# Kernel optimization log

Measured on AMD Instinct MI355X. Metric: run time of the kernel, lower is better.

The kernel has to match this reference:

```python
import jax, jax.numpy as jnp
from jax import lax

D_MODEL = 1024
BATCH = 8
SEQ = 2048
DEPTH = 2

GRID_W = 64
CTX_LEN = 256
D_MIX = D_MODEL

A_HEADS = 6
A_HEAD_DIM = 64
A_WIDTH = A_HEADS * A_HEAD_DIM
DECAY_LORA = 64
ICL_LORA = 64
GATE_LORA = 128
LOG_DECAY_SCALE = 0.606531
GN_EPS = A_HEAD_DIM * 1e-5

B_HEADS = 6
QK_NOPE = 64
QK_ROPE = 32
V_HEAD = 64
B_WIDTH = B_HEADS * V_HEAD
Q_LORA = 768
KV_LORA = 256
ROPE_BASE = 10000.0
Q_BLOCK = 128
ATTN_SCALE = (QK_NOPE + QK_ROPE) ** -0.5

C_WIDTH = D_MIX - A_WIDTH - B_WIDTH
CONV_W = 3

D_FF = -(-8 * D_MODEL // (3 * 256)) * 256

A_IN = 3 * A_WIDTH + DECAY_LORA + ICL_LORA + GATE_LORA
B_IN = Q_LORA + KV_LORA + QK_ROPE
C_IN = 3 * C_WIDTH
P_IN = A_IN + B_IN + C_IN
EPS = 1e-6


def rms_norm(x, g):
    xf = x.astype(jnp.float32)
    y = xf * lax.rsqrt(jnp.mean(xf * xf, axis=-1, keepdims=True) + EPS)
    return (y * g.astype(jnp.float32)).astype(x.dtype)


def shift_prev(u):
    return jnp.pad(u, ((0, 0), (1, 0), (0, 0)))[:, :-1]


def shift_next(u):
    return jnp.pad(u, ((0, 0), (0, 1), (0, 0)))[:, 1:]


def adaln_params(cond, ada_w, ada_b):
    return jnp.split(jax.nn.silu(cond) @ ada_w + ada_b, 6, axis=-1)


def modulated_norm(x, g, shift, scale):
    return rms_norm(x, g) * (1 + scale) + shift


def axial_rope_tables(rows, dtype):
    r_pos, c_pos = jnp.meshgrid(jnp.arange(rows, dtype=jnp.float32),
                                jnp.arange(GRID_W, dtype=jnp.float32), indexing='ij')
    axis_dim = QK_ROPE // 2
    inv_freq = 1.0 / (ROPE_BASE ** (jnp.arange(0, axis_dim, 2, dtype=jnp.float32) / axis_dim))
    ang_r = r_pos.reshape(-1)[:, None] * inv_freq
    ang_c = c_pos.reshape(-1)[:, None] * inv_freq
    return tuple(t.astype(dtype) for t in (jnp.cos(ang_r), jnp.sin(ang_r), jnp.cos(ang_c), jnp.sin(ang_c)))


def rope_axis(x, cos, sin):
    half = x.shape[-1] // 2
    x1, x2 = x[..., :half], x[..., half:]
    return jnp.concatenate([x1 * cos - x2 * sin, x2 * cos + x1 * sin], axis=-1)


def rope_2d(x, tabs):
    cos_r, sin_r, cos_c, sin_c = tabs
    half = QK_ROPE // 2
    return jnp.concatenate([rope_axis(x[..., :half], cos_r, sin_r),
                            rope_axis(x[..., half:], cos_c, sin_c)], axis=-1)


def wkv7_scan(r, w, k, v, a_vec, b_vec, reverse):
    bsz, _, h, n = r.shape
    xs = tuple(jnp.moveaxis(t.astype(jnp.float32), 1, 0) for t in (r, w, k, v, a_vec, b_vec))

    def step(s, inp):
        r_t, w_t, k_t, v_t, a_t, b_t = inp
        sa = jnp.einsum('bhvk,bhk->bhv', s, a_t)
        s = (s * w_t[:, :, None, :] + sa[..., :, None] * b_t[:, :, None, :]
             + v_t[..., :, None] * k_t[:, :, None, :])
        return s, jnp.einsum('bhvk,bhk->bhv', s, r_t)

    s0 = jnp.zeros((bsz, h, n, n), jnp.float32)
    _, y = lax.scan(step, s0, xs, reverse=reverse)
    return jnp.moveaxis(y, 0, 1)


def rwkv7_group(p_ctx, p_lat, tshift_mu, decay_w0, decay_up, icl_a0, icl_up, gate_up,
                k_k, k_a, r_k, lnx_g, lnx_b):
    n_ctx = p_ctx.shape[1]

    def token_shift(p):
        return p + tshift_mu[0] * (shift_prev(p) - p) + tshift_mu[1] * (shift_next(p) - p)

    p = jnp.concatenate([token_shift(p_ctx), token_shift(p_lat)], axis=1)
    bsz, t_all = p.shape[:2]

    def heads(u):
        return u.reshape(bsz, t_all, A_HEADS, A_HEAD_DIM)

    o1, o2, o3 = A_WIDTH, 2 * A_WIDTH, 3 * A_WIDTH
    o4 = o3 + DECAY_LORA
    o5 = o4 + ICL_LORA
    r, k, v = p[..., :o1], p[..., o1:o2], p[..., o2:o3]
    w_lo, a_lo, g_lo = p[..., o3:o4], p[..., o4:o5], p[..., o5:]
    kk = heads(k * k_k).astype(jnp.float32)
    kk = kk * lax.rsqrt(jnp.sum(kk * kk, axis=-1, keepdims=True) + 1e-12)
    rh, vh = heads(r), heads(v)

    def direction(d):
        w = jnp.exp(-LOG_DECAY_SCALE * jax.nn.sigmoid(
            (decay_w0[d] + jnp.tanh(w_lo) @ decay_up[d]).astype(jnp.float32)))
        a = jax.nn.sigmoid((icl_a0[d] + a_lo @ icl_up[d]).astype(jnp.float32))
        k_d = k * (1 + (a.astype(k.dtype) - 1) * k_a)
        return heads(w), heads(k_d), -kk, kk * heads(a)

    w_f, k_f, a_f, b_f = direction(0)
    y_f = wkv7_scan(rh, w_f, k_f, vh, a_f, b_f, reverse=False)

    def to_bwd(u):
        return jnp.concatenate([u[:, n_ctx:], u[:, :n_ctx]], axis=1)

    def from_bwd(u):
        n_lat = t_all - n_ctx
        return jnp.concatenate([u[:, n_lat:], u[:, :n_lat]], axis=1)

    w_b, k_b, a_b, b_b = direction(1)
    y_b = from_bwd(wkv7_scan(*(to_bwd(u) for u in (rh, w_b, k_b, vh, a_b, b_b)), reverse=True))

    y = y_f + y_b
    mu = jnp.mean(y, axis=-1, keepdims=True)
    var = jnp.mean(jnp.square(y - mu), axis=-1, keepdims=True)
    y = ((y - mu) * lax.rsqrt(var + GN_EPS)).reshape(bsz, t_all, A_WIDTH) * lnx_g + lnx_b
    bonus = (jnp.sum(rh * (k_f + k_b) * r_k, axis=-1, keepdims=True) * vh).reshape(bsz, t_all, A_WIDTH)
    gate = jax.nn.sigmoid(g_lo) @ gate_up
    out = (y.astype(p.dtype) + bonus) * gate
    return out[:, :n_ctx], out[:, n_ctx:]


def mla_attend(q_n, q_r, k_n, k_r, v):
    s = jnp.einsum('bqhd,bkhd->bhqk', q_n, k_n) + jnp.einsum('bqhr,bkr->bhqk', q_r, k_r)
    p = jax.nn.softmax(s.astype(jnp.float32) * ATTN_SCALE, axis=-1).astype(v.dtype)
    return jnp.einsum('bhqk,bkhd->bqhd', p, v)


def mla_group(p_lat, p_ctx, q_norm_g, kv_norm_g, w_uq, w_ukv, q_nope_g, k_nope_g, q_rope_g, k_rope_g,
              rope_tabs, need_ctx):
    def queries(p):
        bsz, t = p.shape[:2]
        q = (rms_norm(p[..., :Q_LORA], q_norm_g) @ w_uq).reshape(bsz, t, B_HEADS, QK_NOPE + QK_ROPE)
        return rms_norm(q[..., :QK_NOPE], q_nope_g), rms_norm(q[..., QK_NOPE:], q_rope_g)

    def keys_values(p):
        bsz, t = p.shape[:2]
        kv = (rms_norm(p[..., Q_LORA:Q_LORA + KV_LORA], kv_norm_g) @ w_ukv).reshape(
            bsz, t, B_HEADS, QK_NOPE + V_HEAD)
        k_r = rms_norm(p[..., Q_LORA + KV_LORA:], k_rope_g)
        return rms_norm(kv[..., :QK_NOPE], k_nope_g), k_r, kv[..., QK_NOPE:]

    bsz, n = p_lat.shape[:2]
    n_ctx = p_ctx.shape[1]
    q_n, q_r = queries(p_lat)
    q_r = rope_2d(q_r, tuple(t[:, None, :] for t in rope_tabs))
    k_n, k_r, v = keys_values(p_lat)
    k_r = rope_2d(k_r, rope_tabs)
    kc_n, kc_r, vc = keys_values(p_ctx)
    k_all_n = jnp.concatenate([k_n, kc_n], axis=1)
    k_all_r = jnp.concatenate([k_r, kc_r], axis=1)
    v_all = jnp.concatenate([v, vc], axis=1)

    nb = n // Q_BLOCK

    def blocks(t):
        return jnp.swapaxes(t.reshape((bsz, nb, Q_BLOCK) + t.shape[2:]), 0, 1)

    out = lax.map(lambda qs: mla_attend(qs[0], qs[1], k_all_n, k_all_r, v_all), (blocks(q_n), blocks(q_r)))
    y_lat = jnp.swapaxes(out, 0, 1).reshape(bsz, n, B_WIDTH)
    y_ctx = None
    if need_ctx:
        qc_n, qc_r = queries(p_ctx)
        y_ctx = mla_attend(qc_n, qc_r, kc_n, kc_r, vc).reshape(bsz, n_ctx, B_WIDTH)
    return y_lat, y_ctx


def short_conv_group(p, conv_w):
    b_gate, c_gate, h = p[..., :C_WIDTH], p[..., C_WIDTH:2 * C_WIDTH], p[..., 2 * C_WIDTH:]
    u = c_gate * h
    conv = conv_w[0] * shift_prev(u) + conv_w[1] * u + conv_w[2] * shift_next(u)
    return b_gate * conv


def swiglu(h, w_in, w_out):
    gate, up = jnp.split(h @ w_in, 2, axis=-1)
    return (jax.nn.silu(gate) * up) @ w_out


def setup_inputs(seed: int = 0) -> dict:
    key = jax.random.key(seed)
    ks = iter(jax.random.split(key, 40))
    f32 = jnp.float32

    def nrm(shape, scale):
        return jax.random.normal(next(ks), shape, f32) * scale

    def gain(shape):
        return 1.0 + nrm(shape, 0.02)

    return {
        'x': nrm((BATCH, SEQ, D_MODEL), 1.0),
        'c': nrm((BATCH, D_MODEL), 1.0),
        'ctx': nrm((BATCH, CTX_LEN, D_MODEL), 1.0),
        'c_ctx': nrm((D_MODEL,), 1.0),
        'ada_w': nrm((DEPTH, D_MODEL, 6 * D_MODEL), 0.5 * D_MODEL ** -0.5),
        'ada_b': nrm((DEPTH, 6 * D_MODEL), 0.02),
        'norm1_g': gain((DEPTH, D_MODEL)),
        'norm2_g': gain((DEPTH, D_MODEL)),
        'w_in': nrm((DEPTH, D_MODEL, P_IN), D_MODEL ** -0.5),
        'tshift_mu': jax.random.uniform(next(ks), (DEPTH, 2, A_IN), f32, 0.0, 0.5),
        'decay_w0': nrm((DEPTH, 2, A_WIDTH), 0.5),
        'decay_up': nrm((DEPTH, 2, DECAY_LORA, A_WIDTH), 0.5 * DECAY_LORA ** -0.5),
        'icl_a0': nrm((DEPTH, 2, A_WIDTH), 0.5),
        'icl_up': nrm((DEPTH, 2, ICL_LORA, A_WIDTH), 0.5 * ICL_LORA ** -0.5),
        'gate_up': nrm((DEPTH, GATE_LORA, A_WIDTH), GATE_LORA ** -0.5),
        'k_k': 0.85 + nrm((DEPTH, A_WIDTH), 0.05),
        'k_a': 1.0 + nrm((DEPTH, A_WIDTH), 0.05),
        'r_k': nrm((DEPTH, A_HEADS, A_HEAD_DIM), 0.1),
        'lnx_g': gain((DEPTH, A_WIDTH)),
        'lnx_b': nrm((DEPTH, A_WIDTH), 0.02),
        'q_norm_g': gain((DEPTH, Q_LORA)),
        'kv_norm_g': gain((DEPTH, KV_LORA)),
        'w_uq': nrm((DEPTH, Q_LORA, B_HEADS * (QK_NOPE + QK_ROPE)), Q_LORA ** -0.5),
        'w_ukv': nrm((DEPTH, KV_LORA, B_HEADS * (QK_NOPE + V_HEAD)), KV_LORA ** -0.5),
        'q_nope_g': gain((DEPTH, QK_NOPE)),
        'k_nope_g': gain((DEPTH, QK_NOPE)),
        'q_rope_g': gain((DEPTH, QK_ROPE)),
        'k_rope_g': gain((DEPTH, QK_ROPE)),
        'conv_w': nrm((DEPTH, CONV_W, C_WIDTH), CONV_W ** -0.5),
        'w_out': nrm((DEPTH, D_MIX, D_MODEL), D_MIX ** -0.5),
        'w_ffn_in': nrm((DEPTH, D_MODEL, 2 * D_FF), D_MODEL ** -0.5),
        'w_ffn_out': nrm((DEPTH, D_FF, D_MODEL), D_FF ** -0.5),
    }


def reference(x, c, ctx, c_ctx, ada_w, ada_b, norm1_g, norm2_g, w_in, tshift_mu, decay_w0, decay_up,
              icl_a0, icl_up, gate_up, k_k, k_a, r_k, lnx_g, lnx_b, q_norm_g, kv_norm_g, w_uq, w_ukv,
              q_nope_g, k_nope_g, q_rope_g, k_rope_g, conv_w, w_out, w_ffn_in, w_ffn_out):
    n = x.shape[1]
    ROWS = n // GRID_W
    rope_tabs = axial_rope_tables(ROWS, x.dtype)
    for l in range(DEPTH):
# ... rest of the reference not shown
```

## Files before the change

kernel.hip:

```cpp
#include <hip/hip_runtime.h>
#include <hip/hip_cooperative_groups.h>
#include <cstdio>
namespace cg = cooperative_groups;

#ifndef MULTI_LAUNCH
#define MULTI_LAUNCH 0
#endif

#define DI __device__ __forceinline__
typedef unsigned short bf16_t;
typedef short bf16x8 __attribute__((ext_vector_type(8)));
typedef short s16x4 __attribute__((ext_vector_type(4)));
typedef float f32x4 __attribute__((ext_vector_type(4)));
typedef float f32x2 __attribute__((ext_vector_type(2)));
typedef float f32x16 __attribute__((ext_vector_type(16)));
typedef unsigned u32x4 __attribute__((ext_vector_type(4)));
typedef unsigned u32x2 __attribute__((ext_vector_type(2)));
#define LAS __attribute__((address_space(3)))

constexpr int T_TOK = 18432, TB = 2304, NCTX = 256, NLAT = 2048, DM = 1024;
constexpr int LDPA = 1408, LDPBC = 1920;
constexpr float EPSF = 1e-6f;
constexpr float LOG_DECAY_SCALE = 0.606531f;
constexpr float GN_EPS = 64e-5f;
// ... 186 lines not shown
#pragma unroll
    for (int i = 0; i < 4; ++i) {
      __builtin_amdgcn_global_load_lds((const void __attribute__((address_space(1)))*)(ag[i] + kt * 64), (void LAS*)(sa + (i * 256 + tid) * 16), 16, 0, 0);
      __builtin_amdgcn_global_load_lds((const void __attribute__((address_space(1)))*)(bg[i] + kt * 64), (void LAS*)(sb + (i * 256 + tid) * 16), 16, 0, 0);
    }
  };
  __syncthreads();
  stage(0, 0);
  const int swz = fr >> 1;
  for (int kt = 0; kt < KT; ++kt) {
    asm volatile("s_waitcnt vmcnt(0)" ::: "memory");
    __syncthreads();
    if (kt + 1 < KT) stage(kt + 1, (kt + 1) & 1);
    const char* sa = lds + (kt & 1) * 32768 + (wr * 64 + fr) * 128;
    const char* sb = lds + (kt & 1) * 32768 + 16384 + (wc * 64 + fr) * 128;
#pragma unroll
    for (int kk = 0; kk < 2; ++kk) {
      bf16x8 a[4], b[4];
      const int co = ((kk * 4 + fq) ^ swz) * 16;
#pragma unroll
      for (int m = 0; m < 4; ++m) a[m] = *(const bf16x8*)(sa + m * 2048 + co);
#pragma unroll
      for (int n = 0; n < 4; ++n) b[n] = *(const bf16x8*)(sb + n * 2048 + co);
#pragma unroll
      for (int m = 0; m < 4; ++m)
#pragma unroll
        for (int n = 0; n < 4; ++n) acc[m][n] = __builtin_amdgcn_mfma_f32_16x16x32_bf16(b[n], a[m], acc[m][n], 0, 0, 0);
    }
  }
  epi(acc, row0 + wr * 64, col0 + wc * 64, fr, fq);
}

struct EpiP {
  bf16_t *PA, *PBC;
  DI void operator()(const f32x4 (&acc)[4][4], int r0, int c0, int fr, int fq) const {
    bf16_t* base; int ld, cb;
    if (c0 < LDPA) { base = PA; ld = LDPA; cb = c0; } else { base = PBC; ld = LDPBC; cb = c0 - LDPA; }
#pragma unroll
    for (int m = 0; m < 4; ++m)
#pragma unroll
      for (int n = 0; n < 4; ++n) {
        u32x2 v = {pk_bf16(acc[m][n][0], acc[m][n][1]), pk_bf16(acc[m][n][2], acc[m][n][3])};
        *(u32x2*)(base + (size_t)(r0 + m * 16 + fr) * ld + cb + n * 16 + fq * 4) = v;
      }
  }
};

DI void rope_angle(int pos, int i, float& cs, float& sn) {
  const float invf = __builtin_amdgcn_exp2f(-(float)i * (13.287712379549449f / 8.f));
  float ang = (float)pos * invf;
  float n = rintf(ang * 0.15915494309189535f);
  float r = fmaf(-n, 6.28125f, ang);
  r = fmaf(-n, 1.9353071795864769e-3f, r);
  cs = __cosf(r); sn = __sinf(r);
}

struct EpiQ {
  const float *rstd, *gn, *gr, *rope; bf16_t* Q;
  DI void operator()(const f32x4 (&acc)[4][4], int r0, int c0, int fr, int fq) const {
    if (c0 >= 576) return;
    if (c0 < 384) {
      const int h = c0 >> 6;
#pragma unroll
      for (int m = 0; m < 4; ++m) {
        const int row = r0 + m * 16 + fr; const float rs = rstd[row];
        float ss = 0.f;
#pragma unroll
        for (int n = 0; n < 4; ++n)
#pragma unroll
          for (int j = 0; j < 4; ++j) { float v = acc[m][n][j] * rs; ss += v * v; }
        ss += __shfl_xor(ss, 16); ss += __shfl_xor(ss, 32);
        const float inv = rsqrtf(ss * (1.f / 64.f) + EPSF) * rs * QSCALE;
        const int b = row / TB, s = row % TB;
        bf16_t* dst = Q + ((size_t)(b * 6 + h) * TB + s) * 96;
#pragma unroll
        for (int n = 0; n < 4; ++n) {
          const int d = n * 16 + fq * 4; f32x4 g = *(const f32x4*)(gn + d);
          u32x2 v = {pk_bf16(acc[m][n][0] * inv * g[0], acc[m][n][1] * inv * g[1]), pk_bf16(acc[m][n][2] * inv * g[2], acc[m][n][3] * inv * g[3])};
          *(u32x2*)(dst + d) = v;
        }
      }
    } else {
#pragma unroll
      for (int m = 0; m < 4; ++m) {
        const int row = r0 + m * 16 + fr; const float rs = rstd[row];
        const int b = row / TB, s = row % TB; const bool lat = s >= NCTX; const int sp = s - NCTX;
#pragma unroll
        for (int hh = 0; hh < 2; ++hh) {
          const int h = ((c0 - 384) >> 5) + hh;
          float ss = 0.f;
#pragma unroll
          for (int nn = 0; nn < 2; ++nn)
#pragma unroll
            for (int j = 0; j < 4; ++j) { float v = acc[m][hh * 2 + nn][j] * rs; ss += v * v; }
          ss += __shfl_xor(ss, 16); ss += __shfl_xor(ss, 32);
          const float inv = rsqrtf(ss * (1.f / 32.f) + EPSF) * rs;
          bf16_t* dst = Q + ((size_t)(b * 6 + h) * TB + s) * 96 + 64;
#pragma unroll
          for (int nn = 0; nn < 2; ++nn) {
            const int d = nn * 16 + fq * 4; f32x4 g = *(const f32x4*)(gr + d);
            float o[4];
#pragma unroll
            for (int j = 0; j < 4; ++j) {
              float val = acc[m][hh * 2 + nn][j] * inv * g[j];
              float partner = __shfl_xor(val, 32);
              if (lat) {
                const float* rt = rope + ((nn == 0 ? (sp >> 6) : (sp & 63)) * 8 + ((fq * 4 + j) & 7)) * 2; const float cs = rt[0], sn = rt[1];
                val = fq < 2 ? val * cs - partner * sn : val * cs + partner * sn;
              }
              o[j] = val * QSCALE;
            }
            u32x2 v = {pk_bf16(o[0], o[1]), pk_bf16(o[2], o[3])};
            *(u32x2*)(dst + d) = v;
          }
        }
      }
    }
  }
};

struct EpiK {
  const float *rstd, *gk; bf16_t* Kt;
  DI void operator()(const f32x4 (&acc)[4][4], int r0, int c0, int fr, int fq) const {
    const int h = c0 >> 6;
#pragma unroll
    for (int m = 0; m < 4; ++m) {
      const int row = r0 + m * 16 + fr; const float rs = rstd[row];
      float ss = 0.f;
#pragma unroll
      for (int n = 0; n < 4; ++n)
#pragma unroll
        for (int j = 0; j < 4; ++j) { float v = acc[m][n][j] * rs; ss += v * v; }
      ss += __shfl_xor(ss, 16); ss += __shfl_xor(ss, 32);
      const float inv = rsqrtf(ss * (1.f / 64.f) + EPSF) * rs;
      const int b = row / TB, s = row % TB;
      bf16_t* dst = Kt + ((size_t)(b * 6 + h) * TB + s) * 96;
#pragma unroll
      for (int n = 0; n < 4; ++n) {
        const int d = n * 16 + fq * 4; f32x4 g = *(const f32x4*)(gk + d);
        u32x2 v = {pk_bf16(acc[m][n][0] * inv * g[0], acc[m][n][1] * inv * g[1]), pk_bf16(acc[m][n][2] * inv * g[2], acc[m][n][3] * inv * g[3])};
        *(u32x2*)(dst + d) = v;
      }
    }
  }
};

struct EpiV {
  const float* rstd; bf16_t* VT;
  DI void operator()(const f32x4 (&acc)[4][4], int r0, int c0, int fr, int fq) const {
#pragma unroll
    for (int m = 0; m < 4; ++m)
#pragma unroll
      for (int n = 0; n < 4; ++n) {
        const int row = r0 + m * 16 + fr, col = c0 + n * 16 + fq * 4;
        f32x4 rs = *(const f32x4*)(rstd + col);
        u32x2 v = {pk_bf16(acc[m][n][0] * rs[0], acc[m][n][1] * rs[1]), pk_bf16(acc[m][n][2] * rs[2], acc[m][n][3] * rs[3])};
        *(u32x2*)(VT + (size_t)row * T_TOK + col) = v;
      }
  }
};

struct EpiPost {
  const float *Y, *BON, *mu, *lnx_g, *lnx_b; const bf16_t* PA; bf16_t* YC;
  DI void operator()(const f32x4 (&acc)[4][4], int r0, int c0, int fr, int fq) const {
    const int h = c0 >> 6;
#pragma unroll
    for (int m = 0; m < 4; ++m) {
      const int row = r0 + m * 16 + fr; const int s = row % TB;
      const bool hasprev = (s != 0 && s != NCTX), hasnext = (s != NCTX - 1 && s != TB - 1);
      f32x4 y[4];
      float s1 = 0.f;
#pragma unroll
      for (int n = 0; n < 4; ++n) {
        const size_t o = (size_t)row * 384 + c0 + n * 16 + fq * 4;
        y[n] = *(const f32x4*)(Y + o) + *(const f32x4*)(Y + (size_t)T_TOK * 384 + o);
        s1 += y[n][0] + y[n][1] + y[n][2] + y[n][3];
      }
      s1 += __shfl_xor(s1, 16); s1 += __shfl_xor(s1, 32);
      const float mean = s1 * (1.f / 64.f);
      float s2 = 0.f;
#pragma unroll
      for (int n = 0; n < 4; ++n)
#pragma unroll
        for (int j = 0; j < 4; ++j) { float d = y[n][j] - mean; s2 += d * d; }
      s2 += __shfl_xor(s2, 16); s2 += __shfl_xor(s2, 32);
      const float rstdv = rsqrtf(s2 * (1.f / 64.f) + GN_EPS);
      const float bon = BON[(size_t)row * 6 + h] + BON[(size_t)T_TOK * 6 + (size_t)row * 6 + h];
#pragma unroll
// ... 76 lines not shown
    const f32x4 m0a = *(const f32x4*)(mu + colA), m0b = *(const f32x4*)(mu + colA + 4), m1a = *(const f32x4*)(mu + LDPA + colA), m1b = *(const f32x4*)(mu + LDPA + colA + 4);
#pragma unroll
    for (int j = 0; j < 8; ++j) {
      const float m0 = j < 4 ? m0a[j & 3] : m0b[j & 3], m1 = j < 4 ? m1a[j & 3] : m1b[j & 3];
      float t = c[j] + m0 * (pv[j] * mp - c[j]) + m1 * (nx[j] * mn - c[j]);
      if (l32 < 8) { float e = __expf(2.f * t); t = 1.f - 2.f * __builtin_amdgcn_rcpf(1.f + e); }
      else if (l32 >= 16) t = __builtin_amdgcn_rcpf(1.f + __expf(-t));
      o[j] = t;
    }
    u32x4 w = {pk_bf16(o[0], o[1]), pk_bf16(o[2], o[3]), pk_bf16(o[4], o[5]), pk_bf16(o[6], o[7])};
    if (lane < 8) *(u32x4*)(p.TW + (size_t)row * 64 + lane * 8) = w;
    else if (lane < 16) *(u32x4*)(p.TA + (size_t)row * 64 + (lane - 8) * 8) = w;
    else if (lane < 32) *(u32x4*)(p.TG + (size_t)row * 128 + (lane - 16) * 8) = w;
  }
  float f[8], ss = 0.f, s2 = 0.f, s3 = 0.f, fr_[8];
  unpack8(lq0, f);
#pragma unroll
  for (int j = 0; j < 8; ++j) ss += f[j] * f[j];
  unpack8(lq1, f);
  if (lane < 32) {
#pragma unroll
    for (int j = 0; j < 8; ++j) ss += f[j] * f[j];
  }
  unpack8(lkv, f);
  if (lane < 32) {
#pragma unroll
    for (int j = 0; j < 8; ++j) s2 += f[j] * f[j];
  }
  unpack8(lrp, fr_);
  if (lane < 4) {
#pragma unroll
    for (int j = 0; j < 8; ++j) s3 += fr_[j] * fr_[j];
  }
  ss = red64(ss); s2 = red64(s2);
  s3 += __shfl_xor(s3, 1); s3 += __shfl_xor(s3, 2);
  if (lane == 0) { p.RSTD[row] = rsqrtf(ss * (1.f / 768.f) + EPSF); p.RSTD[T_TOK + row] = rsqrtf(s2 * (1.f / 256.f) + EPSF); }
  {
    const float inv = rsqrtf(s3 * (1.f / 32.f) + EPSF);
    const float* g = p.k_rope_g + l * 32;
    const bool lat = s >= NCTX; const int sp = lat ? s - NCTX : 0;
    const float* rt = p.ROPE + ((lane & 2) ? (sp & 63) : (sp >> 6)) * 16;
    float o[8];
#pragma unroll
    for (int j = 0; j < 8; ++j) {
      float val = fr_[j] * inv * g[(lane & 3) * 8 + j];
      float partner = __shfl_xor(val, 1);
      if (lat) {
        const float cs = rt[2 * j], sn = rt[2 * j + 1];
        val = (lane & 1) == 0 ? val * cs - partner * sn : val * cs + partner * sn;
      }
      o[j] = val;
    }
    if (lane < 4) {
      u32x4 w = {pk_bf16(o[0], o[1]), pk_bf16(o[2], o[3]), pk_bf16(o[4], o[5]), pk_bf16(o[6], o[7])};
#pragma unroll
      for (int hh = 0; hh < 6; ++hh) *(u32x4*)(p.Kt + ((size_t)(b * 6 + hh) * TB + s) * 96 + 64 + lane * 8) = w;
    }
  }
  {
    float bg[8], cc[8], hh[8], cp[8], hp[8], cn[8], hn[8], o[8];
    unpack8(lbg, bg); unpack8(lcc, cc); unpack8(lhh, hh); unpack8(lcp, cp); unpack8(lhp, hp); unpack8(lcn, cn); unpack8(lhn, hn);
    const float* cw = p.conv_w + (size_t)l * 3 * 256;
#pragma unroll
    for (int j = 0; j < 8; ++j) o[j] = bg[j] * (cw[c8 + j] * cp[j] * hp[j] * mp + cw[256 + c8 + j] * cc[j] * hh[j] + cw[512 + c8 + j] * cn[j] * hn[j] * mn);
    u32x4 w = {pk_bf16(o[0], o[1]), pk_bf16(o[2], o[3]), pk_bf16(o[4], o[5]), pk_bf16(o[6], o[7])};
    if (lane < 32) *(u32x4*)(p.HY + (size_t)row * DM + 768 + c8) = w;
  }
}

// ... 184 lines not shown
        kdv[j] = kv[j] * (1.f + (a - 1.f) * kag[j]);
        bv[j] = kkv[j] * a;
      }
      *(f32x4*)(cb + VW * 1024 + fr * 64 + colB) = wv;
      *(f32x4*)(cb + VKD * 1024 + fr * 64 + colB) = kdv;
      *(f32x4*)(cb + VB * 1024 + fr * 64 + colB) = bv;
    }
    __syncthreads();
    {
      const f32x4 rv = *(const f32x4*)(cb + VR * 1024 + st_p * 64 + c4 * 4);
      const f32x4 kdv = *(const f32x4*)(cb + VKD * 1024 + st_p * 64 + c4 * 4);
      float bs = rv[0] * kdv[0] * rkg[0] + rv[1] * kdv[1] * rkg[1] + rv[2] * kdv[2] * rkg[2] + rv[3] * kdv[3] * rkg[3];
      bs = red16(bs);
      if (c4 == 0 && half == 0) p.BON[(size_t)dir * T_TOK * 6 + (size_t)(b * TB + slo + st_p) * 6 + h] = bs;
    }
  };

  f32x2 S0[2], S1[2];
#pragma unroll
  for (int j = 0; j < 2; ++j) { S0[j] = (f32x2){0.f, 0.f}; S1[j] = (f32x2){0.f, 0.f}; }
  __syncthreads();
  issue_loads(0);
  produce(0);
  __syncthreads();
  const int NCH = TB / 16;
  const int rowl = half * 32 + wid * 8 + rp * 2;
  const int inc = dir ? -64 : 64;
  for (int c = 0; c < NCH; ++c) {
    if (c + 1 < NCH) issue_loads(c + 1);
    {
      const float* ps = cb + (dir ? 15 * 64 : 0) + g * 4;
      const float* pv = cb + VV * 1024 + (dir ? 15 * 64 : 0) + rowl;
      float* py = ybuf + (dir ? 15 * 512 : 0) + ((wid * 4 + rp) * 16 + g) * 2;
      f32x4 bw_[3], bkk_[3], bbb_[3], bkd_[3], brr_[3]; f32x2 bvv_[3];
#pragma unroll
      for (int q = 0; q < 2; ++q) {
        bw_[q] = *(const f32x4*)(ps + VW * 1024); bkk_[q] = *(const f32x4*)(ps + VKK * 1024); bbb_[q] = *(const f32x4*)(ps + VB * 1024);
        bkd_[q] = *(const f32x4*)(ps + VKD * 1024); brr_[q] = *(const f32x4*)(ps + VR * 1024); bvv_[q] = *(const f32x2*)pv;
        ps += inc; pv += inc;
      }
#pragma unroll
      for (int ii = 0; ii < 16; ++ii) {
        if (ii + 2 < 16) {
          const int q = (ii + 2) % 3;
          bw_[q] = *(const f32x4*)(ps + VW * 1024); bkk_[q] = *(const f32x4*)(ps + VKK * 1024); bbb_[q] = *(const f32x4*)(ps + VB * 1024);
          bkd_[q] = *(const f32x4*)(ps + VKD * 1024); brr_[q] = *(const f32x4*)(ps + VR * 1024); bvv_[q] = *(const f32x2*)pv;
          ps += inc; pv += inc;
        }
        __builtin_amdgcn_sched_barrier(0x7);
        const int cq = ii % 3;
        const f32x4 cw = bw_[cq], ckk = bkk_[cq], cbb = bbb_[cq], ckd = bkd_[cq], crr = brr_[cq]; const f32x2 cvv = bvv_[cq];
        const f32x2 kk0 = {ckk[0], ckk[1]}, kk1 = {ckk[2], ckk[3]}, w0 = {cw[0], cw[1]}, w1 = {cw[2], cw[3]};
        const f32x2 b0 = {cbb[0], cbb[1]}, b1 = {cbb[2], cbb[3]}, kd0 = {ckd[0], ckd[1]}, kd1 = {ckd[2], ckd[3]};
        const f32x2 r0 = {crr[0], crr[1]}, r1 = {crr[2], crr[3]};
        const f32x2 p0 = S0[0] * kk0 + S0[1] * kk1, p1 = S1[0] * kk0 + S1[1] * kk1;
        const f32x2 u00 = S0[0] * w0 + kd0 * cvv[0], u01 = S0[1] * w1 + kd1 * cvv[0];
        const f32x2 u10 = S1[0] * w0 + kd0 * cvv[1], u11 = S1[1] * w1 + kd1 * cvv[1];
        const float q0 = red16(p0[0] + p0[1]), q1 = red16(p1[0] + p1[1]);
        S0[0] = u00 - b0 * q0; S0[1] = u01 - b1 * q0;
        S1[0] = u10 - b0 * q1; S1[1] = u11 - b1 * q1;
        const f32x2 y0 = S0[0] * r0 + S0[1] * r1, y1 = S1[0] * r0 + S1[1] * r1;
        *(f32x2*)py = (f32x2){y0[0] + y0[1], y1[0] + y1[1]};
        py += dir ? -512 : 512;
      }
    }
    __syncthreads();
    {
      const int slo = chunk_lo(c);
      const float* yp = ybuf + (st_p * 16 + c4) * 32;
      f32x4 a = *(const f32x4*)yp;
#pragma unroll
      for (int i = 1; i < 8; ++i) a += *(const f32x4*)(yp + 4 * i);
      *(f32x2*)(p.Y + (size_t)dir * T_TOK * 384 + (size_t)(b * TB + slo + st_p) * 384 + hc + half * 32 + c4 * 2) = (f32x2){a[0] + a[2], a[1] + a[3]};
    }
    if (c + 1 < NCH) produce(c + 1);
    __syncthreads();
  }
}

DI int lat_tile(int i) { return (i >> 4) * 18 + 2 + (i & 15); }

template <int KSEL> DI void run_phase(const Params& p, int ph, char* lds) {
  const int bid = blockIdx.x, G = gridDim.x, tid = opaque_tid(), lane = tid & 63, wid = tid >> 6;
  if (ph == 0) {
    if (KSEL >= 0 && KSEL != 10) return;
    for (int t = bid; t < 384 + NCONV_W1 + 1; t += G) {
      if (t < 384) adaln_task(p, t, lds);
      else if (t < 384 + NCONV_W1) conv_w1_task(p, 0, t - 384, lds);
      else { for (int e = tid; e < 512; e += 256) { float cs, sn; rope_angle(e >> 3, e & 7, cs, sn); p.ROPE[2 * e] = cs; p.ROPE[2 * e + 1] = sn; } }
    }
    return;
  }
  if (KSEL == 10) return;
  const int l = (ph - 1) / 10, k = (ph - 1) % 10;
  const bool last = (l == 1);
  if (KSEL >= 0 && KSEL != 10 && k != (KSEL == 11 ? 4 : KSEL)) return;
  switch (k) {
    case 0:
      modnorm_rows(p, l, 0, l == 0, false, bid * 4 + wid, G * 4, lane);
      break;
    case 1: {
      EpiP e{p.PA, p.PBC};
      for (int t = bid; t < 144 * 26; t += G) gemm_tile(p.HY, DM, p.Win, DM, DM, (t / 26) * 128, (t % 26) * 128, lds, e);
    } break;
    case 2:
      for (int t = bid; t < T_TOK / 4; t += G) prep_token(p, l, t * 4 + wid, lane);
      break;
    case 3: {
      const int nq = last ? 128 * 5 : 144 * 5;
      EpiQ eq{p.RSTD, p.q_nope_g + l * 64, p.q_rope_g + l * 32, p.ROPE, p.Q};
      EpiK ek{p.RSTD + T_TOK, p.k_nope_g + l * 64, p.Kt};
      EpiV ev{p.RSTD + T_TOK, p.VT};
      for (int t = bid; t < nq + 432 + 432; t += G) {
        if (t < nq) { int i = t / 5; int tm = last ? lat_tile(i) : i; gemm_tile(p.PBC, LDPBC, p.Wuq, 768, 768, tm * 128, (t % 5) * 128, lds, eq); }
        else if (t < nq + 432) { int u = t - nq; gemm_tile(p.PBC + 768, LDPBC, p.WukvK, 256, 256, (u / 3) * 128, (u % 3) * 128, lds, ek); }
        else { int u = t - nq - 432; gemm_tile(p.WvT, 256, p.PBC + 768, LDPBC, 256, (u % 3) * 128, (u / 3) * 128, lds, ev); }
      }
    } break;
    case 4: {
      const int natt = 768 + (last ? 0 : 96);
      if (KSEL != 11) { if (bid < 192) { scan_task(p, l, bid / 24, (bid % 24) >> 2, (bid >> 1) & 1, bid & 1, lds); break; } if (KSEL == 4) break; }
      const int aoff = KSEL == 11 ? 0 : 192;
      for (int t = bid - aoff; t < natt; t += (G - aoff)) {
        if (t < 768) { int bh = t >> 4, qb = t & 15; attn_task(p, bh / 6, bh % 6, NCTX + qb * 128, 0, TB, lds); }
        else { int u = t - 768; int bh = u >> 1, qb = u & 1; attn_task(p, bh / 6, bh % 6, qb * 128, 0, NCTX, lds); }
      }
    } break;
    case 5: {
      EpiPost e{p.Y, p.BON, p.tshift_mu + (size_t)l * 2 * LDPA, p.lnx_g + l * 384, p.lnx_b + l * 384, p.PA, p.HY};
      const int nm = last ? 128 : 144;
      for (int t = bid; t < nm * 3 + NCONV_FF; t += G) {
        if (t < nm * 3) { int i = t / 3; int tm = last ? lat_tile(i) : i; gemm_tile(p.TG, 128, p.Wgate, 128, 128, tm * 128, (t % 3) * 128, lds, e); }
        else conv_ff_task(p, l, t - nm * 3, lds);
      }
    } break;
    case 6: {
      EpiRes e{&p, l, l == 0, 2 * 1024};
      const int nm = last ? 128 : 144;
      for (int t = bid; t < nm * 8; t += G) { int i = t / 8; int tm = last ? lat_tile(i) : i; gemm_tile(p.HY, DM, p.Wout, DM, DM, tm * 128, (t % 8) * 128, lds, e); }
    } break;
    case 7:
      modnorm_rows(p, l, 1, false, last, bid * 4 + wid, G * 4, lane);
      break;
    case 8: {
      EpiFfnIn e{p.ACT};
      const int nm = last ? 128 : 144;
      const int nconv = last ? 0 : NCONV_W1;
      for (int t = bid; t < nm * 44 + nconv; t += G) {
        if (t < nm * 44) { int i = t / 44; int tm = last ? lat_tile(i) : i; gemm_tile(p.HY, DM, p.Wffi, DM, DM, tm * 128, (t % 44) * 128, lds, e); }
        else conv_w1_task(p, 1, t - nm * 44, lds);
      }
    } break;
    case 9: {
      EpiRes e{&p, l, false, 5 * 1024};
      const int nm = last ? 128 : 144;
      for (int t = bid; t < nm * 8; t += G) { int i = t / 8; int tm = last ? lat_tile(i) : i; gemm_tile(p.ACT, 2816, p.Wffo, 2816, 2816, tm * 128, (t % 8) * 128, lds, e); }
    } break;
  }
}


#define XB_TMO      128
#define XB_XCNT(j)  (256  + 64 * (j))
#define XB_XSUB(j)  (1280 + 64 * (j))
#define XB_XGEN(j)  (2304 + 64 * (j))
#define XB_TOP      3328
#define XB_TOPGEN   3392
#define XCD_BAR_WORDS 3456
#define XB_SPIN_CAP (1u << 20)
DI unsigned xb_ld(unsigned* p) { return __hip_atomic_load(p, __ATOMIC_RELAXED, __HIP_MEMORY_SCOPE_AGENT); }
DI unsigned xb_add(unsigned* p, unsigned v) { return __hip_atomic_fetch_add(p, v, __ATOMIC_RELAXED, __HIP_MEMORY_SCOPE_AGENT); }
DI unsigned xb_xcc_id() { return (unsigned)__builtin_amdgcn_s_getreg((3 << 11) | 20) & 0xFu; }
#define XB_SPIN(cond, bar) do { unsigned _sp = 0; while (cond) { __builtin_amdgcn_s_sleep(1); \
    if ((++_sp & 255u) == 0u) { if (xb_ld(&(bar)[XB_TMO])) break; if (_sp > XB_SPIN_CAP) { atomicAdd(&(bar)[XB_TMO], 1u); break; } } } } while (0)
struct XcdBarrier { unsigned* bar; unsigned x; volatile LAS unsigned* st; };
DI XcdBarrier xcd_barrier_post(unsigned* bar, volatile LAS unsigned* st) {
  XcdBarrier b; b.bar = bar; b.x = xb_xcc_id(); b.st = st;
  if (threadIdx.x == 0) (void)xb_add(&bar[XB_XCNT(b.x)], 1u);
  return b;
}
DI void xcd_barrier_complete(unsigned* bar, unsigned x, unsigned& nloc, unsigned& nx) {
  const unsigned G = gridDim.x * gridDim.y * gridDim.z;
  unsigned sum, cnt, mine, sp = 0u;
  for (;;) {
    sum = 0u; cnt = 0u; mine = 0u;
#pragma unroll
    for (unsigned j = 0; j < 16; ++j) { const unsigned c = xb_ld(&bar[XB_XCNT(j)]); sum += c; cnt += (c > 0u) ? 1u : 0u; mine = (j == x) ? c : mine; }
    if (sum == G) break;
    __builtin_amdgcn_s_sleep(1);
    if ((++sp & 255u) == 0u) { if (xb_ld(&bar[XB_TMO])) break; if (sp > XB_SPIN_CAP) { atomicAdd(&bar[XB_TMO], 1u); break; } }
  }
  nloc = mine > 0u ? mine : 1u; nx = cnt > 0u ? cnt : 1u;
}
DI void xcd_barrier(const XcdBarrier& b) {
  asm volatile("s_waitcnt vmcnt(0)" ::: "memory");
  __syncthreads();
  if (threadIdx.x == 0) {
    unsigned* bar = b.bar;
    __builtin_amdgcn_s_waitcnt(0);
    unsigned nloc = b.st[0], nx = b.st[1];
    if (nloc == 0u) { xcd_barrier_complete(bar, b.x, nloc, nx); b.st[0] = nloc; b.st[1] = nx; }
    const unsigned old = xb_add(&bar[XB_XSUB(b.x)], 1u);
    const unsigned gen = old / nloc;
    if (old + 1u == (gen + 1u) * nloc) {
      __builtin_amdgcn_fence(__ATOMIC_RELEASE, "agent");
      asm volatile("s_waitcnt vmcnt(0)" ::: "memory");
      const unsigned og = xb_add(&bar[XB_TOP], 1u);
      const unsigned tg = og / nx;
      if (og + 1u == (tg + 1u) * nx) xb_add(&bar[XB_TOPGEN], 1u);
      else XB_SPIN(xb_ld(&bar[XB_TOPGEN]) == tg, bar);
      __builtin_amdgcn_fence(__ATOMIC_ACQUIRE, "agent");
      xb_add(&bar[XB_XGEN(b.x)], 1u);
      asm volatile("s_waitcnt vmcnt(0)" ::: "memory");
    } else {
      XB_SPIN(xb_ld(&bar[XB_XGEN(b.x)]) == gen, bar);
      __builtin_amdgcn_fence(__ATOMIC_ACQUIRE, "agent");
      asm volatile("s_waitcnt vmcnt(0)" ::: "memory");
    }
  }
  __syncthreads();
}

constexpr int NPHASE = 21;
#if !MULTI_LAUNCH
__global__ void __launch_bounds__(256, 2) mega(Params p, int ph_lo, int ph_hi) {
  __shared__ __attribute__((aligned(16))) char lds[65536 + 16];
  cg::grid_group grid = cg::this_grid();
  volatile LAS unsigned* st = (volatile LAS unsigned*)(lds + 65536);
  if (threadIdx.x == 0) { st[0] = 0u; st[1] = 0u; }
  if (blockIdx.x == 0) for (int i = threadIdx.x; i < XCD_BAR_WORDS; i += 256) p.BAR[i] = 0u;
  __syncthreads();
  XcdBarrier xb;
  for (int ph = ph_lo; ph < ph_hi; ++ph) {
    if (ph == ph_lo + 1) { grid.sync(); xb = xcd_barrier_post(p.BAR, st); }
    else if (ph > ph_lo + 1) xcd_barrier(xb);
    run_phase<-1>(p, ph, lds);
#ifdef DBL_MASK
    if (ph > 0 && ((DBL_MASK >> ((ph - 1) % 10)) & 1)) { xcd_barrier(xb); run_phase<-1>(p, ph, lds); }
#endif
  }
}
#endif
template <int KSEL> __global__ void __launch_bounds__(256, 2) phase_k(Params p, int ph) {
  __shared__ __attribute__((aligned(16))) char lds[65536];
  run_phase<KSEL>(p, ph, lds);
}

extern "C" void kernel_launch(void* const* d_in, const int* in_sizes, int n_in, void* d_out, int out_size, void* d_ws, size_t ws_size, hipStream_t stream) {
  static int grid_blocks = 0;
  if (!grid_blocks) {
    int dev = 0, cus = 0, per_cu = 0;
    (void)hipGetDevice(&dev);
    (void)hipDeviceGetAttribute(&cus, hipDeviceAttributeMultiprocessorCount, dev);
    #if MULTI_LAUNCH
    per_cu = 2;
#else
    (void)hipOccupancyMaxActiveBlocksPerMultiprocessor(&per_cu, mega, 256, 0);
#endif
    if (per_cu > 2) per_cu = 2;
    if (per_cu < 1) per_cu = 1;
    grid_blocks = cus * per_cu;
  }
  Params p{};
  const float** pin = (const float**)&p.x;
  for (int i = 0; i < 32; ++i) pin[i] = (const float*)d_in[i];
  p.out = (float*)d_out;
  char* w = (char*)d_ws;
  size_t off = 0;
  auto take = [&](size_t bytes) { char* r = w + off; off += (bytes + 255) & ~(size_t)255; return r; };
  p.BAR = (unsigned*)take(XCD_BAR_WORDS * 4);
  p.MOD = (float*)take(2 * 9 * 6144 * 4);
  p.ROPE = (float*)take(64 * 8 * 2 * 4);
  p.RSTD = (float*)take(2 * (size_t)T_TOK * 4);
  p.BON = (float*)take(2 * (size_t)T_TOK * 6 * 4);
  p.XCTX = (float*)take((size_t)8 * NCTX * DM * 4);
  p.Win = (bf16_t*)take((size_t)3328 * 1024 * 2);
  p.Wuq = (bf16_t*)take((size_t)640 * 768 * 2);
  p.WukvK = (bf16_t*)take((size_t)384 * 256 * 2);
  p.WvT = (bf16_t*)take((size_t)384 * 256 * 2);
  p.Wgate = (bf16_t*)take((size_t)384 * 128 * 2);
  p.Wdecay = (bf16_t*)take((size_t)2 * 384 * 64 * 2);
  p.Wicl = (bf16_t*)take((size_t)2 * 384 * 64 * 2);
  p.Wout = (bf16_t*)take((size_t)1024 * 1024 * 2);
  p.HY = (bf16_t*)take((size_t)T_TOK * DM * 2);
  p.TW = (bf16_t*)take((size_t)T_TOK * 64 * 2);
  p.TA = (bf16_t*)take((size_t)T_TOK * 64 * 2);
  p.TG = (bf16_t*)take((size_t)T_TOK * 128 * 2);
  char* qkv = take((size_t)T_TOK * 576 * 2 * 2 + (size_t)384 * T_TOK * 2);
  p.Q = (bf16_t*)qkv;
  p.Kt = (bf16_t*)(qkv + (size_t)T_TOK * 576 * 2);
  p.VT = (bf16_t*)(qkv + (size_t)T_TOK * 576 * 2 * 2);
  p.Wffi = (bf16_t*)qkv;
  p.Wffo = (bf16_t*)(qkv + (size_t)5632 * 1024 * 2);
  char* pr = take((size_t)T_TOK * (LDPA + LDPBC) * 2);
  p.PA = (bf16_t*)pr;
  p.PBC = (bf16_t*)(pr + (size_t)T_TOK * LDPA * 2);
  p.Y = (float*)p.PBC;
  p.ACT = (bf16_t*)pr;
  if (off > ws_size) { fprintf(stderr, "workspace too small: need %zu have %zu\n", off, ws_size); }
#if MULTI_LAUNCH
  hipLaunchKernelGGL(phase_k<10>, dim3(grid_blocks), dim3(256), 0, stream, p, 0);
  for (int l = 0; l < 2; ++l) {
    const int b0 = 1 + 10 * l;
    hipLaunchKernelGGL(phase_k<0>, dim3(grid_blocks), dim3(256), 0, stream, p, b0 + 0);
    hipLaunchKernelGGL(phase_k<1>, dim3(grid_blocks), dim3(256), 0, stream, p, b0 + 1);
    hipLaunchKernelGGL(phase_k<2>, dim3(grid_blocks), dim3(256), 0, stream, p, b0 + 2);
    hipLaunchKernelGGL(phase_k<3>, dim3(grid_blocks), dim3(256), 0, stream, p, b0 + 3);
    hipLaunchKernelGGL(phase_k<4>, dim3(192), dim3(256), 0, stream, p, b0 + 4);
    hipLaunchKernelGGL(phase_k<11>, dim3(grid_blocks), dim3(256), 0, stream, p, b0 + 4);
    hipLaunchKernelGGL(phase_k<5>, dim3(grid_blocks), dim3(256), 0, stream, p, b0 + 5);
    hipLaunchKernelGGL(phase_k<6>, dim3(grid_blocks), dim3(256), 0, stream, p, b0 + 6);
    hipLaunchKernelGGL(phase_k<7>, dim3(grid_blocks), dim3(256), 0, stream, p, b0 + 7);
    hipLaunchKernelGGL(phase_k<8>, dim3(grid_blocks), dim3(256), 0, stream, p, b0 + 8);
    hipLaunchKernelGGL(phase_k<9>, dim3(grid_blocks), dim3(256), 0, stream, p, b0 + 9);
  }
#else
  int lo = 0, hi = NPHASE;
  void* args[] = {&p, &lo, &hi};
  hipError_t e = hipLaunchCooperativeKernel((void*)mega, dim3(grid_blocks), dim3(256), args, 0, stream);
  if (e != hipSuccess) fprintf(stderr, "cooperative launch failed: %s (grid %d)\n", hipGetErrorString(e), grid_blocks);
#endif
}
```

Measured before the change: 3.091 ms.

## Fold row sum-of-squares into input GEMM epilogue and merge prep phase

The input-projection epilogue now accumulates per-row sums of squares for the q-lora and kv-lora columns via atomics, and the Q/K/V epilogues turn those into rstd on the fly. This lets the separate prep phase be folded into the Q/K/V GEMM phase, cutting two grid barriers per run. The short-conv tasks move from the gate-GEMM phase into the attention phase, large GEMM tiles are remapped with an XCD-aware block order, and the scan prefetch uses a simpler double buffer. FFN weights get their own workspace instead of aliasing the QKV buffer. Costs are atomic traffic and a zeroing pass over RSTD.

Result: no change. 3.059 ms (-1.0%).

```diff
diff --git a/kernel.hip b/kernel.hip
--- a/kernel.hip
+++ b/kernel.hip
@@ -242,10 +242,23 @@
 }
 
 struct EpiP {
-  bf16_t *PA, *PBC;
+  bf16_t *PA, *PBC; float* SSQ;
   DI void operator()(const f32x4 (&acc)[4][4], int r0, int c0, int fr, int fq) const {
     bf16_t* base; int ld, cb;
     if (c0 < LDPA) { base = PA; ld = LDPA; cb = c0; } else { base = PBC; ld = LDPBC; cb = c0 - LDPA; }
+    if (c0 >= LDPA && cb < 1024) {
+      float* dst = SSQ + (cb < 768 ? 0 : T_TOK);
+#pragma unroll
+      for (int m = 0; m < 4; ++m) {
+        float ss = 0.f;
+#pragma unroll
+        for (int n = 0; n < 4; ++n)
+#pragma unroll
+          for (int j = 0; j < 4; ++j) ss += acc[m][n][j] * acc[m][n][j];
+        ss += __shfl_xor(ss, 16); ss += __shfl_xor(ss, 32);
+        if (fq == 0) atomicAdd(dst + r0 + m * 16 + fr, ss);
+      }
+    }
 #pragma unroll
     for (int m = 0; m < 4; ++m)
 #pragma unroll
@@ -273,7 +286,7 @@
       const int h = c0 >> 6;
 #pragma unroll
       for (int m = 0; m < 4; ++m) {
-        const int row = r0 + m * 16 + fr; const float rs = rstd[row];
+        const int row = r0 + m * 16 + fr; const float rs = rsqrtf(rstd[row] * (1.f / 768.f) + EPSF);
         float ss = 0.f;
 #pragma unroll
         for (int n = 0; n < 4; ++n)
@@ -293,7 +306,7 @@
     } else {
 #pragma unroll
       for (int m = 0; m < 4; ++m) {
-        const int row = r0 + m * 16 + fr; const float rs = rstd[row];
+        const int row = r0 + m * 16 + fr; const float rs = rsqrtf(rstd[row] * (1.f / 768.f) + EPSF);
         const int b = row / TB, s = row % TB; const bool lat = s >= NCTX; const int sp = s - NCTX;
 #pragma unroll
         for (int hh = 0; hh < 2; ++hh) {
@@ -335,7 +348,7 @@
     const int h = c0 >> 6;
 #pragma unroll
     for (int m = 0; m < 4; ++m) {
-      const int row = r0 + m * 16 + fr; const float rs = rstd[row];
+      const int row = r0 + m * 16 + fr; const float rs = rsqrtf(rstd[row] * (1.f / 256.f) + EPSF);
       float ss = 0.f;
 #pragma unroll
       for (int n = 0; n < 4; ++n)
@@ -364,6 +377,8 @@
       for (int n = 0; n < 4; ++n) {
         const int row = r0 + m * 16 + fr, col = c0 + n * 16 + fq * 4;
         f32x4 rs = *(const f32x4*)(rstd + col);
+#pragma unroll
+        for (int j = 0; j < 4; ++j) rs[j] = rsqrtf(rs[j] * (1.f / 256.f) + EPSF);
         u32x2 v = {pk_bf16(acc[m][n][0] * rs[0], acc[m][n][1] * rs[1]), pk_bf16(acc[m][n][2] * rs[2], acc[m][n][3] * rs[3])};
         *(u32x2*)(VT + (size_t)row * T_TOK + col) = v;
       }
@@ -506,9 +521,7 @@
 #pragma unroll
     for (int j = 0; j < 8; ++j) s3 += fr_[j] * fr_[j];
   }
-  ss = red64(ss); s2 = red64(s2);
   s3 += __shfl_xor(s3, 1); s3 += __shfl_xor(s3, 2);
-  if (lane == 0) { p.RSTD[row] = rsqrtf(ss * (1.f / 768.f) + EPSF); p.RSTD[T_TOK + row] = rsqrtf(s2 * (1.f / 256.f) + EPSF); }
   {
     const float inv = rsqrtf(s3 * (1.f / 32.f) + EPSF);
     const float* g = p.k_rope_g + l * 32;
@@ -759,24 +772,18 @@
       const float* ps = cb + (dir ? 15 * 64 : 0) + g * 4;
       const float* pv = cb + VV * 1024 + (dir ? 15 * 64 : 0) + rowl;
       float* py = ybuf + (dir ? 15 * 512 : 0) + ((wid * 4 + rp) * 16 + g) * 2;
-      f32x4 bw_[3], bkk_[3], bbb_[3], bkd_[3], brr_[3]; f32x2 bvv_[3];
-#pragma unroll
-      for (int q = 0; q < 2; ++q) {
-        bw_[q] = *(const f32x4*)(ps + VW * 1024); bkk_[q] = *(const f32x4*)(ps + VKK * 1024); bbb_[q] = *(const f32x4*)(ps + VB * 1024);
-        bkd_[q] = *(const f32x4*)(ps + VKD * 1024); brr_[q] = *(const f32x4*)(ps + VR * 1024); bvv_[q] = *(const f32x2*)pv;
-        ps += inc; pv += inc;
-      }
+      f32x4 cw = *(const f32x4*)(ps + VW * 1024), ckk = *(const f32x4*)(ps + VKK * 1024), cbb = *(const f32x4*)(ps + VB * 1024),
+            ckd = *(const f32x4*)(ps + VKD * 1024), crr = *(const f32x4*)(ps + VR * 1024);
+      f32x2 cvv = *(const f32x2*)pv;
 #pragma unroll
       for (int ii = 0; ii < 16; ++ii) {
-        if (ii + 2 < 16) {
-          const int q = (ii + 2) % 3;
-          bw_[q] = *(const f32x4*)(ps + VW * 1024); bkk_[q] = *(const f32x4*)(ps + VKK * 1024); bbb_[q] = *(const f32x4*)(ps + VB * 1024);
-          bkd_[q] = *(const f32x4*)(ps + VKD * 1024); brr_[q] = *(const f32x4*)(ps + VR * 1024); bvv_[q] = *(const f32x2*)pv;
+        f32x4 nw = cw, nkk = ckk, nbb = cbb, nkd = ckd, nrr = crr; f32x2 nvv = cvv;
+        if (ii < 15) {
           ps += inc; pv += inc;
+          nw = *(const f32x4*)(ps + VW * 1024); nkk = *(const f32x4*)(ps + VKK * 1024); nbb = *(const f32x4*)(ps + VB * 1024);
+          nkd = *(const f32x4*)(ps + VKD * 1024); nrr = *(const f32x4*)(ps + VR * 1024); nvv = *(const f32x2*)pv;
         }
         __builtin_amdgcn_sched_barrier(0x7);
-        const int cq = ii % 3;
-        const f32x4 cw = bw_[cq], ckk = bkk_[cq], cbb = bbb_[cq], ckd = bkd_[cq], crr = brr_[cq]; const f32x2 cvv = bvv_[cq];
         const f32x2 kk0 = {ckk[0], ckk[1]}, kk1 = {ckk[2], ckk[3]}, w0 = {cw[0], cw[1]}, w1 = {cw[2], cw[3]};
         const f32x2 b0 = {cbb[0], cbb[1]}, b1 = {cbb[2], cbb[3]}, kd0 = {ckd[0], ckd[1]}, kd1 = {ckd[2], ckd[3]};
         const f32x2 r0 = {crr[0], crr[1]}, r1 = {crr[2], crr[3]};
@@ -789,6 +796,7 @@
         const f32x2 y0 = S0[0] * r0 + S0[1] * r1, y1 = S1[0] * r0 + S1[1] * r1;
         *(f32x2*)py = (f32x2){y0[0] + y0[1], y1[0] + y1[1]};
         py += dir ? -512 : 512;
+        cw = nw; ckk = nkk; cbb = nbb; ckd = nkd; crr = nrr; cvv = nvv;
       }
     }
     __syncthreads();
@@ -819,26 +827,26 @@
     return;
   }
   if (KSEL == 10) return;
-  const int l = (ph - 1) / 10, k = (ph - 1) % 10;
+  const int l = (ph - 1) / 9, kq = (ph - 1) % 9, k = kq < 2 ? kq : kq + 1;
   const bool last = (l == 1);
+  const int lb = ((G & 7) == 0) ? (bid & 7) * (G >> 3) + (bid >> 3) : bid;
   if (KSEL >= 0 && KSEL != 10 && k != (KSEL == 11 ? 4 : KSEL)) return;
   switch (k) {
     case 0:
+      for (int i = bid * 256 + tid; i < 2 * T_TOK; i += G * 256) p.RSTD[i] = 0.f;
       modnorm_rows(p, l, 0, l == 0, false, bid * 4 + wid, G * 4, lane);
       break;
     case 1: {
-      EpiP e{p.PA, p.PBC};
-      for (int t = bid; t < 144 * 26; t += G) gemm_tile(p.HY, DM, p.Win, DM, DM, (t / 26) * 128, (t % 26) * 128, lds, e);
+      EpiP e{p.PA, p.PBC, p.RSTD};
+      for (int t = lb; t < 144 * 26; t += G) gemm_tile(p.HY, DM, p.Win, DM, DM, (t / 26) * 128, (t % 26) * 128, lds, e);
     } break;
-    case 2:
-      for (int t = bid; t < T_TOK / 4; t += G) prep_token(p, l, t * 4 + wid, lane);
-      break;
     case 3: {
       const int nq = last ? 128 * 5 : 144 * 5;
       EpiQ eq{p.RSTD, p.q_nope_g + l * 64, p.q_rope_g + l * 32, p.ROPE, p.Q};
       EpiK ek{p.RSTD + T_TOK, p.k_nope_g + l * 64, p.Kt};
       EpiV ev{p.RSTD + T_TOK, p.VT};
-      for (int t = bid; t < nq + 432 + 432; t += G) {
+      for (int t = bid; t < nq + 432 + 432 + T_TOK / 4; t += G) {
+        if (t >= nq + 864) { prep_token(p, l, (t - nq - 864) * 4 + wid, lane); continue; }
         if (t < nq) { int i = t / 5; int tm = last ? lat_tile(i) : i; gemm_tile(p.PBC, LDPBC, p.Wuq, 768, 768, tm * 128, (t % 5) * 128, lds, eq); }
         else if (t < nq + 432) { int u = t - nq; gemm_tile(p.PBC + 768, LDPBC, p.WukvK, 256, 256, (u / 3) * 128, (u % 3) * 128, lds, ek); }
         else { int u = t - nq - 432; gemm_tile(p.WvT, 256, p.PBC + 768, LDPBC, 256, (u % 3) * 128, (u / 3) * 128, lds, ev); }
@@ -848,23 +856,21 @@
       const int natt = 768 + (last ? 0 : 96);
       if (KSEL != 11) { if (bid < 192) { scan_task(p, l, bid / 24, (bid % 24) >> 2, (bid >> 1) & 1, bid & 1, lds); break; } if (KSEL == 4) break; }
       const int aoff = KSEL == 11 ? 0 : 192;
-      for (int t = bid - aoff; t < natt; t += (G - aoff)) {
+      for (int t = bid - aoff; t < natt + NCONV_FF; t += (G - aoff)) {
         if (t < 768) { int bh = t >> 4, qb = t & 15; attn_task(p, bh / 6, bh % 6, NCTX + qb * 128, 0, TB, lds); }
-        else { int u = t - 768; int bh = u >> 1, qb = u & 1; attn_task(p, bh / 6, bh % 6, qb * 128, 0, NCTX, lds); }
+        else if (t < natt) { int u = t - 768; int bh = u >> 1, qb = u & 1; attn_task(p, bh / 6, bh % 6, qb * 128, 0, NCTX, lds); }
+        else conv_ff_task(p, l, t - natt, lds);
       }
     } break;
     case 5: {
       EpiPost e{p.Y, p.BON, p.tshift_mu + (size_t)l * 2 * LDPA, p.lnx_g + l * 384, p.lnx_b + l * 384, p.PA, p.HY};
       const int nm = last ? 128 : 144;
-      for (int t = bid; t < nm * 3 + NCONV_FF; t += G) {
-        if (t < nm * 3) { int i = t / 3; int tm = last ? lat_tile(i) : i; gemm_tile(p.TG, 128, p.Wgate, 128, 128, tm * 128, (t % 3) * 128, lds, e); }
-        else conv_ff_task(p, l, t - nm * 3, lds);
-      }
+      for (int t = bid; t < nm * 3; t += G) { int i = t / 3; int tm = last ? lat_tile(i) : i; gemm_tile(p.TG, 128, p.Wgate, 128, 128, tm * 128, (t % 3) * 128, lds, e); }
     } break;
     case 6: {
       EpiRes e{&p, l, l == 0, 2 * 1024};
       const int nm = last ? 128 : 144;
-      for (int t = bid; t < nm * 8; t += G) { int i = t / 8; int tm = last ? lat_tile(i) : i; gemm_tile(p.HY, DM, p.Wout, DM, DM, tm * 128, (t % 8) * 128, lds, e); }
+      for (int t = lb; t < nm * 8; t += G) { int i = t / 8; int tm = last ? lat_tile(i) : i; gemm_tile(p.HY, DM, p.Wout, DM, DM, tm * 128, (t % 8) * 128, lds, e); }
     } break;
     case 7:
       modnorm_rows(p, l, 1, false, last, bid * 4 + wid, G * 4, lane);
@@ -873,7 +879,7 @@
       EpiFfnIn e{p.ACT};
       const int nm = last ? 128 : 144;
       const int nconv = last ? 0 : NCONV_W1;
-      for (int t = bid; t < nm * 44 + nconv; t += G) {
+      for (int t = lb; t < nm * 44 + nconv; t += G) {
         if (t < nm * 44) { int i = t / 44; int tm = last ? lat_tile(i) : i; gemm_tile(p.HY, DM, p.Wffi, DM, DM, tm * 128, (t % 44) * 128, lds, e); }
         else conv_w1_task(p, 1, t - nm * 44, lds);
       }
@@ -881,7 +887,7 @@
     case 9: {
       EpiRes e{&p, l, false, 5 * 1024};
       const int nm = last ? 128 : 144;
-      for (int t = bid; t < nm * 8; t += G) { int i = t / 8; int tm = last ? lat_tile(i) : i; gemm_tile(p.ACT, 2816, p.Wffo, 2816, 2816, tm * 128, (t % 8) * 128, lds, e); }
+      for (int t = lb; t < nm * 8; t += G) { int i = t / 8; int tm = last ? lat_tile(i) : i; gemm_tile(p.ACT, 2816, p.Wffo, 2816, 2816, tm * 128, (t % 8) * 128, lds, e); }
     } break;
   }
 }
@@ -948,7 +954,7 @@
   __syncthreads();
 }
 
-constexpr int NPHASE = 21;
+constexpr int NPHASE = 19;
 #if !MULTI_LAUNCH
 __global__ void __launch_bounds__(256, 2) mega(Params p, int ph_lo, int ph_hi) {
   __shared__ __attribute__((aligned(16))) char lds[65536 + 16];
@@ -962,9 +968,6 @@
     if (ph == ph_lo + 1) { grid.sync(); xb = xcd_barrier_post(p.BAR, st); }
     else if (ph > ph_lo + 1) xcd_barrier(xb);
     run_phase<-1>(p, ph, lds);
-#ifdef DBL_MASK
-    if (ph > 0 && ((DBL_MASK >> ((ph - 1) % 10)) & 1)) { xcd_barrier(xb); run_phase<-1>(p, ph, lds); }
-#endif
   }
 }
 #endif
@@ -1017,8 +1020,8 @@
   p.Q = (bf16_t*)qkv;
   p.Kt = (bf16_t*)(qkv + (size_t)T_TOK * 576 * 2);
   p.VT = (bf16_t*)(qkv + (size_t)T_TOK * 576 * 2 * 2);
-  p.Wffi = (bf16_t*)qkv;
-  p.Wffo = (bf16_t*)(qkv + (size_t)5632 * 1024 * 2);
+  p.Wffi = (bf16_t*)take((size_t)5632 * 1024 * 2);
+  p.Wffo = (bf16_t*)take((size_t)2816 * 1024 * 2);
   char* pr = take((size_t)T_TOK * (LDPA + LDPBC) * 2);
   p.PA = (bf16_t*)pr;
   p.PBC = (bf16_t*)(pr + (size_t)T_TOK * LDPA * 2);
```
